# Kernel tuning notes

Hardware: AMD Instinct MI355X
Metric: run time of the kernel (lower is better)

## Reference

```python
"""Two-layer hybrid streaming-encoder trunk (chunk-causal).

Layer 0 (even): macaron half-step SwiGLU -> parallel head groups
  [A: Conformer convolution module | B: forgetting attention (FoX) with QK-norm]
  sharing one combined input projection and one output projection -> macaron half-step SwiGLU.
Layer 1 (odd): macaron half-step SwiGLU -> C: short gated convolution mixer
  (y = W_out(B * conv3(C * h))) -> macaron half-step SwiGLU.

Input  x: (BATCH, SEQ, D_MODEL) float32
Output  : (BATCH, SEQ, D_MODEL) float32
"""
import math
import jax, jax.numpy as jnp
from jax import lax
import numpy as np

D_MODEL = 1024
BATCH = 8
SEQ = 4096
DEPTH = 2

D_FF = 2816
FFN_RES = 0.5
D_CONV = D_MODEL // 2
CONV_A_WIDTH = 31
N_HEADS_B = 8
HEAD_DIM = 64
D_ATTN = N_HEADS_B * HEAD_DIM
Q_BLOCK = 128
CONV_C_WIDTH = 3
D_SHORT = D_MODEL
N_EVEN = (DEPTH + 1) // 2
N_ODD = DEPTH // 2
D_IN_EVEN = 2 * D_CONV + 3 * D_ATTN + N_HEADS_B
D_IN_ODD = 3 * D_SHORT
EPS = 1e-6


def rmsnorm(x, g):
    xf = x.astype(jnp.float32)
    y = xf * lax.rsqrt(jnp.mean(xf * xf, axis=-1, keepdims=True) + EPS)
    return (y * g.astype(jnp.float32)).astype(x.dtype)


def swiglu(x, w_gate, w_up, w_down):
    return (jax.nn.silu(x @ w_gate) * (x @ w_up)) @ w_down


def causal_depthwise_conv(x, w):
    k_width = w.shape[0]
    return lax.conv_general_dilated(
        x, w[:, None, :].astype(x.dtype), window_strides=(1,),
        padding=[(k_width - 1, 0)],
        dimension_numbers=("NWC", "WIO", "NWC"),
        feature_group_count=x.shape[-1])


def forgetting_attention(q, k, v, log_f):
    b, s_len, h, dh = q.shape
    nb = s_len // Q_BLOCK
    scale = 1.0 / math.sqrt(dh)
    cum = jnp.cumsum(log_f, axis=1).transpose(0, 2, 1)
    qh = q.transpose(0, 2, 1, 3)
    kh = k.transpose(0, 2, 1, 3)
    vh = v.transpose(0, 2, 1, 3)
    q_blocks = qh.reshape(b, h, nb, Q_BLOCK, dh).transpose(2, 0, 1, 3, 4)
    f_blocks = cum.reshape(b, h, nb, Q_BLOCK).transpose(2, 0, 1, 3)
    q_pos = jnp.arange(s_len).reshape(nb, Q_BLOCK)
    k_pos = jnp.arange(s_len)

    def block(args):
        qi, fi, pi = args
        logits = jnp.einsum("bhqd,bhkd->bhqk", qi, kh,
                            preferred_element_type=jnp.float32) * scale
        logits = logits + fi[..., None] - cum[:, :, None, :]
        logits = jnp.where(k_pos[None, :] <= pi[:, None], logits, -jnp.inf)
        p = jax.nn.softmax(logits, axis=-1)
        return jnp.einsum("bhqk,bhkd->bhqd", p.astype(vh.dtype), vh)

    o = lax.map(block, (q_blocks, f_blocks, q_pos))
    return o.transpose(1, 0, 3, 2, 4).reshape(b, s_len, h * dh)


def even_mixer(h, w_in, b_f, conv_w, conv_b, conv_norm, q_norm, k_norm, w_out):
    b, s_len, _ = h.shape
    z = h @ w_in
    splits = np.cumsum([D_CONV, D_CONV, D_ATTN, D_ATTN, D_ATTN]).tolist()
    u, g, q, k, v, f_logit = jnp.split(z, splits, axis=-1)
    a = u * jax.nn.sigmoid(g)
    a = causal_depthwise_conv(a, conv_w) + conv_b
    a = jax.nn.silu(rmsnorm(a, conv_norm))
    q = rmsnorm(q.reshape(b, s_len, N_HEADS_B, HEAD_DIM), q_norm)
    k = rmsnorm(k.reshape(b, s_len, N_HEADS_B, HEAD_DIM), k_norm)
    v = v.reshape(b, s_len, N_HEADS_B, HEAD_DIM)
    log_f = jax.nn.log_sigmoid(f_logit.astype(jnp.float32) + b_f.astype(jnp.float32))
    o = forgetting_attention(q, k, v, log_f)
    return jnp.concatenate([a, o.astype(a.dtype)], axis=-1) @ w_out


def odd_mixer(h, w_in, conv_w, w_out):
    z = h @ w_in
    gate_b, gate_c, hh = jnp.split(z, 3, axis=-1)
    y = gate_b * causal_depthwise_conv(gate_c * hh, conv_w)
    return y @ w_out


def setup_inputs(seed: int = 0) -> dict:
    key = jax.random.key(seed)
    ks = iter(jax.random.split(key, 32))
    f32 = jnp.float32

    def nrm(shape, fan_in):
        return jax.random.normal(next(ks), shape, f32) * (fan_in ** -0.5)

    def gain(shape):
        return 1.0 + 0.02 * jax.random.normal(next(ks), shape, f32)

    return {
        "x": jax.random.normal(next(ks), (BATCH, SEQ, D_MODEL), f32),
        "ffn1_norm": gain((DEPTH, D_MODEL)),
        "ffn1_w_gate": nrm((DEPTH, D_MODEL, D_FF), D_MODEL),
        "ffn1_w_up": nrm((DEPTH, D_MODEL, D_FF), D_MODEL),
        "ffn1_w_down": nrm((DEPTH, D_FF, D_MODEL), D_FF),
        "mix_norm": gain((DEPTH, D_MODEL)),
        "ffn2_norm": gain((DEPTH, D_MODEL)),
        "ffn2_w_gate": nrm((DEPTH, D_MODEL, D_FF), D_MODEL),
        "ffn2_w_up": nrm((DEPTH, D_MODEL, D_FF), D_MODEL),
        "ffn2_w_down": nrm((DEPTH, D_FF, D_MODEL), D_FF),
        "ev_w_in": nrm((N_EVEN, D_MODEL, D_IN_EVEN), D_MODEL),
        "ev_b_f": jax.random.uniform(next(ks), (N_EVEN, N_HEADS_B), f32, 1.0, 5.0),
        "ev_conv_w": nrm((N_EVEN, CONV_A_WIDTH, D_CONV), CONV_A_WIDTH),
        "ev_conv_b": 0.01 * jax.random.normal(next(ks), (N_EVEN, D_CONV), f32),
        "ev_conv_norm": gain((N_EVEN, D_CONV)),
        "ev_q_norm": gain((N_EVEN, HEAD_DIM)),
        "ev_k_norm": gain((N_EVEN, HEAD_DIM)),
        "ev_w_out": nrm((N_EVEN, D_CONV + D_ATTN, D_MODEL), D_CONV + D_ATTN),
        "od_w_in": nrm((N_ODD, D_MODEL, D_IN_ODD), D_MODEL),
        "od_conv_w": nrm((N_ODD, CONV_C_WIDTH, D_SHORT), CONV_C_WIDTH),
        "od_w_out": nrm((N_ODD, D_SHORT, D_MODEL), D_SHORT),
    }


def reference(x, ffn1_norm, ffn1_w_gate, ffn1_w_up, ffn1_w_down, mix_norm,
              ffn2_norm, ffn2_w_gate, ffn2_w_up, ffn2_w_down,
              ev_w_in, ev_b_f, ev_conv_w, ev_conv_b, ev_conv_norm, ev_q_norm,
              ev_k_norm, ev_w_out, od_w_in, od_conv_w, od_w_out):
    for layer in range(DEPTH):
        x = x + FFN_RES * swiglu(rmsnorm(x, ffn1_norm[layer]), ffn1_w_gate[layer],
                                 ffn1_w_up[layer], ffn1_w_down[layer])
        h = rmsnorm(x, mix_norm[layer])
        if layer % 2 == 0:
            i = layer // 2
            x = x + even_mixer(h, ev_w_in[i], ev_b_f[i], ev_conv_w[i], ev_conv_b[i],
                               ev_conv_norm[i], ev_q_norm[i], ev_k_norm[i], ev_w_out[i])
        else:
            i = layer // 2
            x = x + odd_mixer(h, od_w_in[i], od_conv_w[i], od_w_out[i])
        x = x + FFN_RES * swiglu(rmsnorm(x, ffn2_norm[layer]), ffn2_w_gate[layer],
                                 ffn2_w_up[layer], ffn2_w_down[layer])
    return x
```

## Files before the change

### kernel.hip

```cpp
#include <hip/hip_runtime.h>
#include <hip/hip_cooperative_groups.h>
#include <cstdio>
#include <cstdint>
#include <cmath>
namespace cg = cooperative_groups;
namespace pg8 {
#define PG8_LAS __attribute__((address_space(3)))
typedef unsigned short bf16_t;
typedef short bf16x8 __attribute__((ext_vector_type(8)));
typedef float f32x4 __attribute__((ext_vector_type(4)));
typedef unsigned u32x4 __attribute__((ext_vector_type(4)));
constexpr int BM = 256, BK = 64, HALF = 128, HTB = HALF * BK * 2  , STAGE_BYTES = 8 * HTB, NXCD = 8;
#ifndef PG8_WGM
#define PG8_WGM 8
#endif
constexpr int WGM = PG8_WGM;

__host__ __device__ __forceinline__ int lds_byte(int r, int c) { const int st = (r >> 4) * 2 + (c >> 5), rr = r & 15, cc = c & 31, ob = rr * 64 + cc * 2; return st * 1024 + (ob ^ (((ob >> 9) & 1) << 5)); }
__host__ __device__ __forceinline__ void stage_rc(int b, int& R, int& C) { const int st = b / 1024, sb = b % 1024, swz = sb ^ (((sb >> 9) & 1) << 5); R = (st >> 1) * 16 + swz / 64; C = (st & 1) * 32 + (swz % 64) / 2; }
__host__ __device__ __forceinline__ int perm32(int rho) { const int n = rho >> 4, i = rho & 15; return 8 * (i >> 2) + 4 * n + (i & 3); }

struct Unit { int pm, pn; };
struct Gemm { const bf16_t* A; const bf16_t* Bt; int M, N, K; };

struct StaticOrder {
    int nM, nN, nwg, G, c;
    __host__ __device__ void init(int M, int N, int G_, int c_) { nM = M / BM; nN = N / BM; nwg = nM * nN; G = G_; c = c_; }
    __host__ __device__ bool next(int i, Unit& u) const {
        const long L = (long)i * G + c; if (L >= nwg) return false;
        int wgid = (int)L; { const int q = nwg / NXCD, r = nwg % NXCD, xcd = wgid % NXCD, off = wgid / NXCD; wgid = (xcd < r ? xcd * (q + 1) : r * (q + 1) + (xcd - r) * q) + off; }
        const int nig = WGM * nN, gid = wgid / nig, fm = gid * WGM, gsz = (nM - fm) < WGM ? (nM - fm) : WGM;
        u.pm = fm + ((wgid % nig) % gsz); u.pn = (wgid % nig) / gsz; return true;
    }
    __device__ __forceinline__ void a_ready(const Unit&) const {}
    __device__ __forceinline__ void done(const Unit&) const {}
};

__device__ __forceinline__ unsigned cvt_pk_bf16(float lo, float hi) { unsigned r; asm volatile("v_cvt_pk_bf16_f32 %0, %1, %2" : "=v"(r) : "v"(lo), "v"(hi)); return r; }
typedef float f32x2 __attribute__((ext_vector_type(2)));
constexpr float RMS_EPS = 1e-6f;
constexpr float LOG2E = 1.4426950408889634f;
__device__ __forceinline__ float rstd_row(const float* ssp, int row, int fq) {
    const f32x4 v = *(const f32x4*)(ssp + (size_t)row * 16 + fq * 4);
    float s = (v[0] + v[1]) + (v[2] + v[3]);
    s += __shfl_xor(s, 16); s += __shfl_xor(s, 32);
    return __builtin_amdgcn_rsqf(s * (1.0f / 1024.0f) + RMS_EPS);
}
constexpr int RTAB_OFF = STAGE_BYTES + 1024, RT_MAX = 14;
template <class Sched> __device__ __forceinline__ void rtab_fill(PG8_LAS unsigned char* lds, const float* ssp, const Sched& S) {
    PG8_LAS float* rtab = (PG8_LAS float*)(lds + RTAB_OFF); Unit u; const int tid = threadIdx.x;
    for (int i = 0; i < RT_MAX && S.next(i, u); ++i) { const int r = tid >> 1, hf = tid & 1;
        const f32x4* p = (const f32x4*)(ssp + (size_t)(u.pm * BM + r) * 16 + hf * 8); const f32x4 a = p[0], b = p[1];
        float s = ((a[0] + a[1]) + (a[2] + a[3])) + ((b[0] + b[1]) + (b[2] + b[3])); s += __shfl_xor(s, 1);
        if (hf == 0) rtab[i * BM + r] = __builtin_amdgcn_rsqf(s * (1.0f / 1024.0f) + RMS_EPS); }
}
__device__ __forceinline__ void rstd_rows(const float* ssp, int row0, int fq, float (&rs)[2][4], int ui, int lrow0, PG8_LAS unsigned char* lds) {
    if (ui < RT_MAX) { const PG8_LAS float* rtab = (const PG8_LAS float*)(lds + RTAB_OFF) + ui * BM + lrow0;
#pragma unroll
        for (int ai = 0; ai < 2; ++ai)
#pragma unroll
            for (int m = 0; m < 4; ++m) rs[ai][m] = rtab[ai * HALF + m * 16];
        return; }
    f32x4 v[2][4];
#pragma unroll
    for (int ai = 0; ai < 2; ++ai)
#pragma unroll
        for (int m = 0; m < 4; ++m) v[ai][m] = *(const f32x4*)(ssp + (size_t)(row0 + ai * HALF + m * 16) * 16 + fq * 4);
#pragma unroll
    for (int ai = 0; ai < 2; ++ai)
#pragma unroll
        for (int m = 0; m < 4; ++m) { float s = (v[ai][m][0] + v[ai][m][1]) + (v[ai][m][2] + v[ai][m][3]); s += __shfl_xor(s, 16); s += __shfl_xor(s, 32); rs[ai][m] = __builtin_amdgcn_rsqf(s * (1.0f / 1024.0f) + RMS_EPS); }
}
__device__ __forceinline__ void store16_wt(const __amdgpu_buffer_rsrc_t rsrc, unsigned byte_off, const u32x4 v) { __builtin_amdgcn_raw_buffer_store_b128(v, rsrc, byte_off, 0, 16); }
__device__ __forceinline__ float sigmoid_f(float x) { return __builtin_amdgcn_rcpf(1.0f + __builtin_amdgcn_exp2f(-x * LOG2E)); }
__device__ __forceinline__ float silu_f(float x) { return x * sigmoid_f(x); }
__device__ __forceinline__ u32x4 pack8(const f32x4 a, const f32x4 b) { u32x4 w; w.x = cvt_pk_bf16(a[0], a[1]); w.y = cvt_pk_bf16(a[2], a[3]); w.z = cvt_pk_bf16(b[0], b[1]); w.w = cvt_pk_bf16(b[2], b[3]); return w; }

struct EpiSwiglu {
    static constexpr bool PERM = true, AFTER_DRAIN = false;
    bf16_t* H; const float* ssp; int ldh;
    template <class Sched> __device__ __forceinline__ void phase_prologue(PG8_LAS unsigned char* lds, const Sched& S) const { rtab_fill(lds, ssp, S); }
    __device__ __forceinline__ void operator()(const f32x4 (&acc)[2][2][4][2], const Unit& u, int wr, int wc, int fr, int fq, int ui, PG8_LAS unsigned char* lds) const {
        const int row0 = u.pm * BM + wr * 64 + fr, col0 = u.pn * HALF + wc * 32 + 8 * fq;
        float rsv[2][4]; rstd_rows(ssp, row0, fq, rsv, ui, wr * 64 + fr, lds);
        const __amdgpu_buffer_rsrc_t hrs = __builtin_amdgcn_make_buffer_rsrc(H, 0, 0x7fffffff, 0x00020000);
#pragma unroll
        for (int ai = 0; ai < 2; ++ai)
#pragma unroll
            for (int m = 0; m < 4; ++m) {
                const int row = row0 + ai * HALF + m * 16; const float rs = rsv[ai][m];
                f32x4 h[2]; const float nrs = -rs * LOG2E, irr = __builtin_amdgcn_rcpf(rs * rs);
                const f32x4 irr4 = (f32x4){irr, irr, irr, irr};
#pragma unroll
                for (int n = 0; n < 2; ++n) { const f32x4 g = acc[ai][0][m][n], up = acc[ai][1][m][n]; const f32x4 t = g * nrs; f32x4 e;
#pragma unroll
                    for (int j = 0; j < 4; ++j) e[j] = __builtin_amdgcn_exp2f(t[j]);
                    const f32x4 d = __builtin_elementwise_fma(e, irr4, irr4); f32x4 r;
#pragma unroll
                    for (int j = 0; j < 4; ++j) r[j] = __builtin_amdgcn_rcpf(d[j]);
                    h[n] = (g * up) * r; }
                store16_wt(hrs, (unsigned)(row * ldh + col0) * 2u, pack8(h[0], h[1]));
            }
    }
};
template <bool FINAL> struct EpiResid {
    static constexpr bool PERM = true, AFTER_DRAIN = false;
    float* xout; bf16_t* xb; float* ssp; float alpha;
    template <class Sched> __device__ __forceinline__ void phase_prologue(PG8_LAS unsigned char*, const Sched&) const {}
    __device__ __forceinline__ void operator()(const f32x4 (&acc)[2][2][4][2], const Unit& u, int wr, int wc, int fr, int fq, int ui, PG8_LAS unsigned char* lds) const {
        const int row0 = u.pm * BM + wr * 64 + fr, col0 = u.pn * BM + wc * 32 + 8 * fq;
        const __amdgpu_buffer_rsrc_t xrs = __builtin_amdgcn_make_buffer_rsrc(xb, 0, 0x7fffffff, 0x00020000);
        u32x4 xv[8][2];
#pragma unroll
        for (int it = 0; it < 8; ++it) { const size_t off = (size_t)(row0 + (it >> 2) * HALF + (it & 3) * 16) * 1024 + col0; xv[it][0] = *(const u32x4*)(xb + off); xv[it][1] = *(const u32x4*)(xb + off + HALF); }
#pragma unroll
        for (int it = 0; it < 8; ++it) {
            const int ai = it >> 2, m = it & 3;
            const int row = row0 + ai * HALF + m * 16; const size_t off = (size_t)row * 1024 + col0; f32x4 sq = (f32x4){0.f, 0.f, 0.f, 0.f};
#pragma unroll
            for (int bj = 0; bj < 2; ++bj) {
                const u32x4 xw = xv[it][bj];
                const f32x4 a0 = (f32x4){__uint_as_float(xw.x << 16), __uint_as_float(xw.x & 0xffff0000u), __uint_as_float(xw.y << 16), __uint_as_float(xw.y & 0xffff0000u)};
                const f32x4 a1 = (f32x4){__uint_as_float(xw.z << 16), __uint_as_float(xw.z & 0xffff0000u), __uint_as_float(xw.w << 16), __uint_as_float(xw.w & 0xffff0000u)};
                const f32x4 v0 = a0 + acc[ai][bj][m][0] * alpha, v1 = a1 + acc[ai][bj][m][1] * alpha;
                if constexpr (FINAL) { __builtin_nontemporal_store(v0, (f32x4*)(xout + off + bj * HALF)); __builtin_nontemporal_store(v1, (f32x4*)(xout + off + bj * HALF + 4)); }
                else {
                    store16_wt(xrs, (unsigned)(off + bj * HALF) * 2u, pack8(v0, v1));
                    sq = __builtin_elementwise_fma(v0, v0, sq); sq = __builtin_elementwise_fma(v1, v1, sq); }
            }
            if constexpr (!FINAL) { float s = (sq[0] + sq[1]) + (sq[2] + sq[3]); s += __shfl_xor(s, 16); s += __shfl_xor(s, 32); if (fq == 0) ssp[(size_t)row * 16 + u.pn * 4 + wc] = s; }
        }
    }
};
struct EpiEvenIn {
    static constexpr bool PERM = true, AFTER_DRAIN = false;
    bf16_t* QK; bf16_t* VA; float* LF; const float* ssp; const float* qg; const float* kg; const float* bfp;
    template <class Sched> __device__ __forceinline__ void phase_prologue(PG8_LAS unsigned char* lds, const Sched& S) const { rtab_fill(lds, ssp, S); }
    __device__ __forceinline__ void operator()(const f32x4 (&acc)[2][2][4][2], const Unit& u, int wr, int wc, int fr, int fq, int ui, PG8_LAS unsigned char* lds) const {
        const int row0 = u.pm * BM + wr * 64 + fr; const int pn = u.pn;
        float rsv[2][4]; rstd_rows(ssp, row0, fq, rsv, ui, wr * 64 + fr, lds);
        if (pn < 4) {
            const int col0 = 512 + pn * HALF + wc * 32 + 8 * fq;
#pragma unroll
            for (int ai = 0; ai < 2; ++ai)
#pragma unroll
                for (int m = 0; m < 4; ++m) { const int row = row0 + ai * HALF + m * 16; const float rs = rsv[ai][m]; f32x4 h[2];
#pragma unroll
                    for (int n = 0; n < 2; ++n) { const f32x4 uu = acc[ai][0][m][n] * rs, g = acc[ai][1][m][n] * rs;
#pragma unroll
                        for (int j = 0; j < 4; ++j) h[n][j] = uu[j] * sigmoid_f(g[j]); }
                    *(u32x4*)(VA + (size_t)row * 1024 + col0) = pack8(h[0], h[1]); }
        } else if (pn < 8) {
            const bool isk = pn >= 6; const int head = 4 * (pn & 1) + wc; const float* gp = isk ? kg : qg; const float post = isk ? 1.0f : 0.125f * LOG2E;
            f32x4 gn[2][2];
#pragma unroll
            for (int bj = 0; bj < 2; ++bj)
#pragma unroll
                for (int n = 0; n < 2; ++n) gn[bj][n] = *(const f32x4*)(gp + 32 * bj + 8 * fq + 4 * n) * post;
            const int col0 = (isk ? 512 : 0) + head * 64 + 8 * fq;
#pragma unroll
            for (int ai = 0; ai < 2; ++ai)
#pragma unroll
                for (int m = 0; m < 4; ++m) { const int row = row0 + ai * HALF + m * 16; const float rs = rsv[ai][m]; f32x4 v[2][2]; float s = 0.f;
#pragma unroll
                    for (int bj = 0; bj < 2; ++bj)
#pragma unroll
                        for (int n = 0; n < 2; ++n) { v[bj][n] = acc[ai][bj][m][n] * rs; s += (v[bj][n][0] * v[bj][n][0] + v[bj][n][1] * v[bj][n][1]) + (v[bj][n][2] * v[bj][n][2] + v[bj][n][3] * v[bj][n][3]); }
                    s += __shfl_xor(s, 16); s += __shfl_xor(s, 32);
                    const float hr = __builtin_amdgcn_rsqf(s * (1.0f / 64.0f) + RMS_EPS);
#pragma unroll
                    for (int bj = 0; bj < 2; ++bj) *(u32x4*)(QK + (size_t)row * 1024 + col0 + 32 * bj) = pack8(v[bj][0] * hr * gn[bj][0], v[bj][1] * hr * gn[bj][1]); }
        } else if (pn < 10) {
            const int col0 = (pn - 8) * BM + wc * 32 + 8 * fq;
#pragma unroll
            for (int ai = 0; ai < 2; ++ai)
#pragma unroll
                for (int m = 0; m < 4; ++m) { const int row = row0 + ai * HALF + m * 16; const float rs = rsv[ai][m];
#pragma unroll
                    for (int bj = 0; bj < 2; ++bj) *(u32x4*)(VA + (size_t)row * 1024 + col0 + bj * HALF) = pack8(acc[ai][bj][m][0] * rs, acc[ai][bj][m][1] * rs); }
        } else {
// ... 475 lines not shown
  #define ENDW(tt) do{ if((tt)+3<NT){WAIT_BAR(2);} else if((tt)+2<NT){WAIT_BAR(1);} else {WAIT_BAR(0);} }while(0)
  for(;t+1<NT;t+=2){
    STEP(pB0,pB1,pA0,pA1,t,(t+3<NT),(t+1<NT),(t+1<NT));       ENDW(t);   RESC(); ROT();
    STEP(pA0,pA1,pB0,pB1,t+1,(t+4<NT),(t+2<NT),(t+2<NT));     ENDW(t+1); RESC(); ROT();
  }
  STEP(pB0,pB1,pA0,pA1,NT-1,false,false,false); RESC();
  { float sacc=pB0[0]+pB0[1]; _Pragma("unroll") for(int r=2;r<16;++r)sacc+=pB0[r]; _Pragma("unroll") for(int r=0;r<16;++r)sacc+=pB1[r]; l_reg+=sacc;
    pw0=(u32x4){PKW(pB0,0),PKW(pB0,2),PKW(pB0,4),PKW(pB0,6)};pw1=(u32x4){PKW(pB0,8),PKW(pB0,10),PKW(pB0,12),PKW(pB0,14)};pw2=(u32x4){PKW(pB1,0),PKW(pB1,2),PKW(pB1,4),PKW(pB1,6)};pw3=(u32x4){PKW(pB1,8),PKW(pB1,10),PKW(pB1,12),PKW(pB1,14)};
    SBAR(); pv(o,vb0+sl_cur,PAF(0),PAF(1),PAF(2),PAF(3)); }
  #undef PKW
  #undef PAF
  #undef VFR
  #undef PIN
  #undef MX3
  #undef GAPA
  #undef GAPB
  #undef EX
  #undef VRD
  #undef KRD
  #undef STEP
  #undef ENDW
  {auto rr=__builtin_amdgcn_permlane32_swap(__float_as_uint(l_reg),__float_as_uint(l_reg),false,false);l_reg=__uint_as_float(rr[0])+__uint_as_float(rr[1]);}
  if(hi==0)wsf[32+r32]=l_reg;asm volatile("s_waitcnt lgkmcnt(0)":::"memory");
  float rli[16];
  #pragma unroll
  for(int r=0;r<16;++r)rli[r]=__builtin_amdgcn_rcpf(wsf[32+crow(r,hi)]);
  bf16*Ow=O+(rowbase+q0+wid*QBLK)*DM+h*D;
  { bf16*stg=(bf16*)(shm+LDS_OST)+wid*2048;
    #pragma unroll
    for(int r=0;r<16;++r){const int orow=crow(r,hi);
      #pragma unroll
      for(int d0=0;d0<2;++d0)stg[orow*64+d0*32+r32]=__float2bfloat16(o[d0][r]*rli[r]);}
    asm volatile("s_waitcnt lgkmcnt(0)":::"memory");
    #pragma unroll
    for(int i=0;i<4;++i){const int row=i*8+(lane>>3),ch=lane&7; const u32x4 v=*(const u32x4*)(stg+row*64+ch*8); ATTN_STORE16(Ow+(long)row*DM+ch*8,v);} }
  asm volatile("s_waitcnt lgkmcnt(0)\n\ts_barrier":::"memory");
  #undef DMA_K
  #undef DMA_V
  #undef BFRAG
  #undef AFRAG
  #undef ABLD
  #undef SETB
  #undef CMASK
  #undef START
  #undef RESC
  #undef ROT
}
constexpr int ATTN_LDS_BYTES=LDS_BYTES;
#undef SBAR
#undef WAIT_BAR
}
constexpr int NWAVES = 8;
constexpr int TOK = 8 * 4096, DM = 1024, DFF = 2816, SEQL = 4096;
constexpr int N_GU = 2 * DFF, N_EVIN = 2816  , N_ODIN = 3072;
constexpr size_t MiB = 1u << 20;
constexpr size_t GU_BYTES = (size_t)N_GU * DM * 2, DN_BYTES = (size_t)DM * DFF * 2;
constexpr size_t WS_WGU = 2 * MiB;
constexpr size_t WS_WDN = WS_WGU + 4 * GU_BYTES;
constexpr size_t WS_WEVIN = WS_WDN + 4 * DN_BYTES;
constexpr size_t WS_WEVOUT = WS_WEVIN + (size_t)N_EVIN * DM * 2;
constexpr size_t WS_WODIN = WS_WEVOUT + (size_t)DM * DM * 2;
constexpr size_t WS_WODOUT = WS_WODIN + (size_t)N_ODIN * DM * 2;
constexpr size_t WS_WEND = WS_WODOUT + (size_t)DM * DM * 2;
static_assert(WS_WEND <= 88 * MiB, "weights");
constexpr size_t WS_SSP = 88 * MiB;
constexpr size_t WS_LF = 90 * MiB, WS_FC = 91 * MiB;
constexpr size_t WS_FC8 = 92 * MiB;
constexpr size_t WS_XB = 96 * MiB;
constexpr size_t WS_H = 160 * MiB;
constexpr size_t WS_QK = 160 * MiB, WS_VA = 224 * MiB, WS_CAT = 288 * MiB;
constexpr size_t WS_END = 352 * MiB;
constexpr int LDS_BYTES = 147456;
constexpr int MISC_OFF = 131072 + 320;
constexpr size_t WS_CTL = 0, CTL_ZERO_BYTES = 65536; constexpr int CW_BAR = 4096; constexpr int CW_QUEUE = 8192;
constexpr int N_PHASES = 16;

#define GAS __attribute__((address_space(1)))
#define LAS __attribute__((address_space(3)))
typedef unsigned short bf16;
typedef unsigned v4u __attribute__((ext_vector_type(4)));
typedef float f32x4 __attribute__((ext_vector_type(4)));
#define LDS_WAIT() asm volatile("s_waitcnt lgkmcnt(0)" ::: "memory")
__device__ __forceinline__ unsigned pk2(float lo, float hi) { return pg8::cvt_pk_bf16(lo, hi); }
__device__ __forceinline__ float bf_lo(unsigned w) { return __uint_as_float(w << 16); }
__device__ __forceinline__ float bf_hi(unsigned w) { return __uint_as_float(w & 0xffff0000u); }
__device__ __forceinline__ float wave_sum(float v) {
#pragma unroll
    for (int o = 1; o < 64; o <<= 1) v += __shfl_xor(v, o);
    return v;
}

struct Args { const float* in[21]; float* out; unsigned char* ws; int ph_lo, ph_hi; };
struct P0Item { const float* src; const float* gain; bf16* dst; int N, col0, nvalid, K, drow0, k0; };
__device__ __forceinline__ void p0_load(const P0Item& d, f32x4 (&v)[8], int lane) {
    const int kr = lane >> 3, c4 = (lane & 7) * 4;
#pragma unroll
    for (int i = 0; i < 8; ++i) { const int kk = 8 * i + kr; v[i] = (f32x4){0.f, 0.f, 0.f, 0.f};
        if (c4 < d.nvalid) { v[i] = __builtin_nontemporal_load((const f32x4*)(d.src + (size_t)(d.k0 + kk) * d.N + d.col0 + c4)); if (d.gain) v[i] = v[i] * d.gain[d.k0 + kk]; } }
}
__device__ __forceinline__ void p0_store(const P0Item& d, const f32x4 (&v)[8], LAS float* scr, int lane) {
    const int kr = lane >> 3, c4 = (lane & 7) * 4;
#pragma unroll
    for (int i = 0; i < 8; ++i) { LAS float* s = scr + (8 * i + kr) * 33 + c4; s[0] = v[i][0]; s[1] = v[i][1]; s[2] = v[i][2]; s[3] = v[i][3]; }
    LDS_WAIT(); asm volatile("" ::: "memory");
    const int c8 = lane & 7;
#pragma unroll
    for (int j = 0; j < 4; ++j) { const int n = (lane >> 3) + 8 * j; const LAS float* s = scr + (8 * c8) * 33 + n;
// ... 32 lines not shown
    r -= I_ODIN;
    { const int nbn = DM / 32, kb = r / nbn, nb = r % nbn;
        d.src = A.in[20]; d.N = DM; d.col0 = 32 * nb; d.dst = (bf16*)(ws + WS_WODOUT); d.drow0 = 32 * nb; d.k0 = 64 * kb; return d; }
}

constexpr int P0_EARLY = I_GU + I_DN, SHADOW_N = P0_NITEMS - P0_EARLY, SHADOW_PER_SEAM = 256 * (NWAVES - 1);
__device__ __forceinline__ int early_item_id(int j) { return j < I_GU ? j : 4 * I_GU + (j - I_GU); }
__device__ __forceinline__ int shadow_item_id(int j) {
    constexpr int B0 = 4 * I_GU + 4 * I_DN;
    if (j < I_EVIN) return B0 + j; j -= I_EVIN;
    if (j < I_OUT) return B0 + I_EVIN + j; j -= I_OUT;
    if (j < I_GU) return I_GU + j; j -= I_GU;
    if (j < I_DN) return 4 * I_GU + I_DN + j; j -= I_DN;
    if (j < I_GU) return 2 * I_GU + j; j -= I_GU;
    if (j < I_DN) return 4 * I_GU + 2 * I_DN + j; j -= I_DN;
    if (j < I_ODIN) return B0 + I_EVIN + I_OUT + j; j -= I_ODIN;
    if (j < I_OUT) return B0 + I_EVIN + I_OUT + I_ODIN + j; j -= I_OUT;
    if (j < I_GU) return 3 * I_GU + j; j -= I_GU;
    return 4 * I_GU + 3 * I_DN + j;
}
static_assert(I_EVIN <= 1 * SHADOW_PER_SEAM && I_EVIN + I_OUT <= 4 * SHADOW_PER_SEAM && I_EVIN + I_OUT + I_GU <= 5 * SHADOW_PER_SEAM && I_EVIN + I_OUT + I_GU + I_DN <= 6 * SHADOW_PER_SEAM &&
              I_EVIN + I_OUT + 2 * I_GU + I_DN <= 7 * SHADOW_PER_SEAM && I_EVIN + I_OUT + 2 * I_GU + 2 * I_DN <= 8 * SHADOW_PER_SEAM && I_EVIN + I_OUT + 2 * I_GU + 2 * I_DN + I_ODIN <= 9 * SHADOW_PER_SEAM &&
              I_EVIN + 2 * I_OUT + 2 * I_GU + 2 * I_DN + I_ODIN <= 11 * SHADOW_PER_SEAM && I_EVIN + 2 * I_OUT + 3 * I_GU + 2 * I_DN + I_ODIN <= 12 * SHADOW_PER_SEAM && SHADOW_N <= 13 * SHADOW_PER_SEAM, "shadow conversion deadlines");
__device__ __forceinline__ void p0_prologue(const Args& A, LAS unsigned char* lds, int gw, int NGW, int wave, int lane, bool deferred) {
    LAS float* scr = (LAS float*)(lds + wave * 16384);
    unsigned char* ws = A.ws;
    { const int NIT = deferred ? P0_EARLY : P0_NITEMS;
#define P0_ID(i_) (deferred ? early_item_id(i_) : (i_))
      int it = gw; P0Item d; f32x4 v[8];
      if (it < NIT) { d = p0_decode(A, P0_ID(it)); p0_load(d, v, lane); }
      while (it < NIT) { const int nit = it + NGW; P0Item dn = d; f32x4 vn[8];
#pragma unroll
          for (int i = 0; i < 8; ++i) vn[i] = v[i];
          if (nit < NIT) { dn = p0_decode(A, P0_ID(nit)); p0_load(dn, vn, lane); }
          p0_store(d, v, scr, lane); d = dn;
#pragma unroll
          for (int i = 0; i < 8; ++i) v[i] = vn[i];
          it = nit; }
#undef P0_ID
    }
    const float* x = A.in[0]; bf16* XB = (bf16*)(ws + WS_XB); float* ssp = (float*)(ws + WS_SSP);
    for (int m = gw; m < TOK; m += NGW) {
        const f32x4* xr = (const f32x4*)(x + (size_t)m * DM) + lane; f32x4 v[4]; float s = 0.f;
#pragma unroll
        for (int j = 0; j < 4; ++j) { v[j] = __builtin_nontemporal_load(xr + 64 * j); s += (v[j].x * v[j].x + v[j].y * v[j].y) + (v[j].z * v[j].z + v[j].w * v[j].w); }
        s = wave_sum(s);
        unsigned long long* o8 = (unsigned long long*)(XB + (size_t)m * DM) + lane;
#pragma unroll
        for (int j = 0; j < 4; ++j) o8[64 * j] = (unsigned long long)pk2(v[j].x, v[j].y) | ((unsigned long long)pk2(v[j].z, v[j].w) << 32);
        if (lane < 16) ssp[(size_t)m * 16 + lane] = (lane == 0) ? s : 0.f;
    }
}

__device__ __forceinline__ void prep_even(const Args& A, LAS unsigned char* lds, int vcu, int G, int tid, int wave, int lane) {
    unsigned char* ws = A.ws;
    if (wave == 0 && vcu < 64) {
        const int gw = vcu; const f32x4* lf4 = (const f32x4*)((const float*)(ws + WS_LF) + (size_t)gw * SEQL) + lane * 16; f32x4 v[16];
#pragma unroll
        for (int i = 0; i < 16; ++i) v[i] = lf4[i];
        float run = 0.f;
#pragma unroll
        for (int i = 0; i < 16; ++i) { v[i].x += run; v[i].y += v[i].x; v[i].z += v[i].y; v[i].w += v[i].z; run = v[i].w; }
        float incl = run;
#pragma unroll
        for (int o = 1; o < 64; o <<= 1) { const float t = __shfl_up(incl, o); if (lane >= o) incl += t; }
        const float base = incl - run;
        f32x4* fc4 = (f32x4*)((float*)(ws + WS_FC) + (size_t)gw * SEQL) + lane * 16; v4u* f8 = (v4u*)((unsigned long long*)(ws + WS_FC8) + (size_t)gw * SEQL) + lane * 32;
#pragma unroll
        for (int i = 0; i < 16; ++i) { f32x4 bb = (v[i] + base) * (-pg8::LOG2E); fc4[i] = bb; unsigned lo_[4], hi_[4];
#pragma unroll
            for (int j = 0; j < 4; ++j) { const float x = bb[j]; const unsigned h_ = pk2(x, 0.f) & 0xffffu; const float r1 = x - __uint_as_float(h_ << 16); const unsigned d_ = pk2(r1, 0.f) & 0xffffu;
                const float r2 = r1 - __uint_as_float(d_ << 16); const unsigned l_ = pk2(r2, 0.f) & 0xffffu; lo_[j] = h_ | (d_ << 16); hi_[j] = l_ | 0x3F800000u; }
            f8[2 * i] = (v4u){lo_[0], hi_[0], lo_[1], hi_[1]}; f8[2 * i + 1] = (v4u){lo_[2], hi_[2], lo_[3], hi_[3]}; }
    }
    const bf16* VA = (const bf16*)(ws + WS_VA); bf16* CAT = (bf16*)(ws + WS_CAT);
    const float* cw = A.in[12]; const float* cb = A.in[13]; const float* cn = A.in[14];
    const int cp = tid & 255, th = tid >> 8;
    typedef float f32x2p __attribute__((ext_vector_type(2)));
    f32x2p wk[31];
#pragma unroll
    for (int k = 0; k < 31; ++k) wk[k] = *(const f32x2p*)(cw + k * 512 + 2 * cp);
    const float b0 = cb[2 * cp], b1 = cb[2 * cp + 1], g0 = cn[2 * cp], g1 = cn[2 * cp + 1];
    LAS unsigned* tile = (LAS unsigned*)lds;
    typedef float f32x2w __attribute__((ext_vector_type(2)));
    LAS f32x2w* outb = (LAS f32x2w*)(lds + 62 * 1024);
    LAS float* red = (LAS float*)(lds + 62 * 1024 + 65536);
    LAS float* rst = red + 128;
#define CONV_LOAD(tl_, buf) do { const int row0_ = (tl_) * 32, t0_ = row0_ & (SEQL - 1); _Pragma("unroll") for (int k_ = 0; k_ < 8; ++k_) { const int c_ = tid + k_ * NWAVES * 64; const int r_ = c_ >> 6, ch_ = c_ & 63; buf[k_] = (v4u){0u, 0u, 0u, 0u}; \
        if (c_ < 62 * 64 && t0_ + r_ - 30 >= 0) buf[k_] = *(const v4u*)(VA + (size_t)(row0_ + r_ - 30) * 1024 + 512 + ch_ * 8); } } while (0)
#define CONV_STORE(buf) do { _Pragma("unroll") for (int k_ = 0; k_ < 8; ++k_) { const int c_ = tid + k_ * NWAVES * 64; if (c_ < 62 * 64) *(LAS v4u*)(tile + (c_ >> 6) * 256 + (c_ & 63) * 4) = buf[k_]; } } while (0)
    v4u cur[8]; int tl = vcu; if (tl < TOK / 32) CONV_LOAD(tl, cur);
    while (tl < TOK / 32) {
        const int row0 = tl * 32;
        CONV_STORE(cur);
        __syncthreads();
        const int tn = tl + G; if (tn < TOK / 32) CONV_LOAD(tn, cur);
#pragma unroll 1
        for (int g = 0; g < 2; ++g) {
            f32x2p av[8];
#pragma unroll
            for (int j = 0; j < 8; ++j) av[j] = (f32x2p){b0, b1};
            const LAS unsigned* tp = tile + (th * 16 + g * 8) * 256 + cp;
#pragma unroll
            for (int i = 0; i < 38; ++i) { const unsigned w = tp[i * 256]; const f32x2p xv = (f32x2p){bf_lo(w), bf_hi(w)};
#pragma unroll
                for (int j = 0; j < 8; ++j) { const int k = i - j; if (k >= 0 && k < 31) av[j] = __builtin_elementwise_fma(wk[k], xv, av[j]); } }
// ... 145 lines not shown

#ifndef ATTN_V2
#define ATTN_V2 1
#endif
#if ATTN_V2
#define ATTN_CALL(b_, h_, qb_) attn_body::attn_unit<40>((b_), (h_), (qb_), (const attn_body::bf16*)QK, (const attn_body::bf16*)QK + 512, (const attn_body::bf16*)VA, (attn_body::bf16*)CAT + 512, (const attn_body::u32x4*)(ws + WS_FC8) + (size_t)((b_) * 8 + (h_)) * (SEQL / 2), js_, (char*)lds_raw)
#else
#define ATTN_CALL(b_, h_, qb_) do { (void)js_; att::attn_unit((b_), (h_), (qb_), QK, VA, CAT, FC, (char*)lds_raw); } while (0)
#endif
#ifndef MK_COOP
#define MK_COOP 1
#endif
__global__ void __launch_bounds__(NWAVES * 64, 2) trunk_fwd(Args args) {
    extern __shared__ __attribute__((aligned(16))) unsigned char lds_raw[];
    LAS unsigned char* lds = (LAS unsigned char*)lds_raw;
    cg::grid_group grid = cg::this_grid();
    const int tid = threadIdx.x, lane = tid & 63, wave = __builtin_amdgcn_readfirstlane(tid >> 6);
    const int G = gridDim.x; const int bx = blockIdx.x; const int vcu = (G % 8 == 0) ? (bx % 8) * (G / 8) + bx / 8 : bx;
    unsigned char* ws = args.ws;
    bf16* XB = (bf16*)(ws + WS_XB); bf16* HB = (bf16*)(ws + WS_H); float* ssp = (float*)(ws + WS_SSP);
    bf16* QK = (bf16*)(ws + WS_QK); bf16* VA = (bf16*)(ws + WS_VA); bf16* CAT = (bf16*)(ws + WS_CAT);
    const int lo = args.ph_lo, hi = args.ph_hi;
    volatile LAS unsigned* MISC = (volatile LAS unsigned*)(lds + MISC_OFF);
    if (tid < 32) MISC[tid] = 0u;
    __syncthreads();
    XcdBarrier bar = xcd_barrier_post((unsigned*)(ws + WS_CTL) + CW_BAR, MISC + 8);
#ifndef PH_MASK
#define PH_MASK 0xFFFF
#endif
#define IN(k) ((((PH_MASK) >> (k)) & 1) && lo <= (k) && (k) < hi)
#ifndef DUP_PHASE
#define DUP_PHASE -1
#endif
#ifndef DUP_MASK
#define DUP_MASK 0
#endif
#define REP(k) for (int rep_ = 0; rep_ < ((((DUP_MASK) >> (k)) & 1) ? 2 : 1); ++rep_)
#ifndef SYNC_EXTRA
#define SYNC_EXTRA 0
#endif
#define SEAM(k) do { if (IN(k) && IN((k) + 1)) { if ((k) == 0) grid.sync(); else xcd_barrier_shadow(bar, args, lds, (k), bx, wave, lane, deferred); for (int e_ = 0; e_ < ((k) == 1 ? SYNC_EXTRA : 0); ++e_) xcd_barrier(bar); } } while (0)
#define GEMM_GU(w) do { pg8::Gemm g{XB, (const bf16*)(ws + WS_WGU + (size_t)(w) * GU_BYTES), TOK, N_GU, DM}; pg8::StaticOrder S; S.init(TOK, N_GU, G, bx); \
        pg8::EpiSwiglu E{HB, ssp, DFF}; pg8::gemm_phase<pg8::EpiSwiglu, pg8::StaticOrder, true, true>(lds, g, S, E); } while (0)
#define GEMM_DN(w, FIN) do { pg8::Gemm g{HB, (const bf16*)(ws + WS_WDN + (size_t)(w) * DN_BYTES), TOK, DM, DFF}; pg8::StaticOrder S; S.init(TOK, DM, G, bx); \
        pg8::EpiResid<FIN> E{args.out, XB, ssp, 0.5f}; pg8::gemm_phase<pg8::EpiResid<FIN>, pg8::StaticOrder, true, true>(lds, g, S, E); } while (0)
#define GEMM_OUT(ASRC, WOFF) do { pg8::Gemm g{ASRC, (const bf16*)(ws + (WOFF)), TOK, DM, DM}; pg8::StaticOrder S; S.init(TOK, DM, G, bx); \
        pg8::EpiResid<false> E{args.out, XB, ssp, 1.0f}; pg8::gemm_phase<pg8::EpiResid<false>, pg8::StaticOrder, true, true>(lds, g, S, E); } while (0)

    const bool deferred = (G == 256) && lo == 0 && hi == N_PHASES;
    if (IN(0)) REP(0) { p0_prologue(args, lds, vcu * NWAVES + wave, G * NWAVES, wave, lane, deferred); } SEAM(0);
    if (IN(1)) { GEMM_GU(0); if ((DUP_PHASE) == 1) GEMM_GU(0); } SEAM(1);
    if (IN(2)) { GEMM_DN(0, false); } SEAM(2);
    if (IN(3)) REP(3) { pg8::Gemm g{XB, (const bf16*)(ws + WS_WEVIN), TOK, N_EVIN, DM}; pg8::StaticOrder S; S.init(TOK, N_EVIN, G, bx);
        pg8::EpiEvenIn E{QK, VA, (float*)(ws + WS_LF), ssp, args.in[15], args.in[16], args.in[11]}; pg8::gemm_phase<pg8::EpiEvenIn, pg8::StaticOrder, true, true>(lds, g, S, E); } SEAM(3);
    if (IN(4)) REP(4) { prep_even(args, lds, vcu, G, tid, wave, lane); } SEAM(4);
    if (IN(5)) REP(5) { const float* FC = (const float*)(ws + WS_FC);
        float qkb; { float a = fabsf(args.in[15][lane]), b = fabsf(args.in[16][lane]);
#pragma unroll
            for (int o = 1; o < 64; o <<= 1) { a = fmaxf(a, __shfl_xor(a, o)); b = fmaxf(b, __shfl_xor(b, o)); }
            qkb = __uint_as_float(__builtin_amdgcn_readfirstlane(__float_as_uint(64.0f * 0.125f * pg8::LOG2E * a * b * 1.01f))); }
        unsigned* qctr = (unsigned*)(ws + WS_CTL) + CW_QUEUE; const int nq = (G >= 8) ? 8 : 1; const int myq = bx % nq;
        for (int qi = 0; qi < nq; ++qi) { const int q = (myq + qi) % nq;
          for (;;) {
            if (tid == 0) MISC[16] = atomicAdd(qctr + 64 * q, 1u);
            __syncthreads(); const int un = (int)MISC[16]; __syncthreads();
            if (un >= 1024 / nq) break;
            int bh, qb; if (nq == 8) { qb = 15 - (un >> 3); bh = q * 8 + (un & 7); } else { qb = 15 - (un >> 6); bh = un & 63; }
            int js_ = 0;
#if ATTN_V2
            { const float* fcr = FC + (size_t)bh * SEQL; const int ntile = 4 * qb + 4; const float ref = fcr[256 * qb]; int ln_ = threadIdx.x & 63; asm volatile("" : "+v"(ln_));
              const bool c = (ln_ < ntile - 4) && (ref - fcr[64 * ln_ + 63] > 2.0f * qkb + 40.0f);
              js_ = (int)__builtin_popcountll(__ballot(c)) & ~1; js_ = __builtin_amdgcn_readfirstlane(js_); }
#endif
            ATTN_CALL(bh >> 3, bh & 7, qb); } } } SEAM(5);
    if (IN(6)) GEMM_OUT(CAT, WS_WEVOUT); SEAM(6);
    if (IN(7)) GEMM_GU(1); SEAM(7);
    if (IN(8)) GEMM_DN(1, false); SEAM(8);
    if (IN(9)) GEMM_GU(2); SEAM(9);
    if (IN(10)) GEMM_DN(2, false); SEAM(10);
    if (IN(11)) REP(11) { pg8::Gemm g{XB, (const bf16*)(ws + WS_WODIN), TOK, N_ODIN, DM}; pg8::StaticOrder S; S.init(TOK, N_ODIN, G, bx);
        pg8::EpiOddIn E{VA  , QK  , ssp}; pg8::gemm_phase<pg8::EpiOddIn, pg8::StaticOrder, true, true>(lds, g, S, E); } SEAM(11);
    if (IN(12)) REP(12) { conv_odd(args, vcu, G, tid); } SEAM(12);
    if (IN(13)) GEMM_OUT(CAT  , WS_WODOUT); SEAM(13);
    if (IN(14)) GEMM_GU(3); SEAM(14);
    if (IN(15)) GEMM_DN(3, true);
#undef IN
#undef SEAM
}

extern "C" void kernel_launch(void* const* d_in, const int* in_sizes, int n_in, void* d_out, int out_size, void* d_ws, size_t ws_size, hipStream_t stream) {
    static int grid = 0;
    if (grid == 0) {
        if (n_in != 21 || in_sizes[0] != TOK * DM || out_size != TOK * DM || ws_size < WS_END) { fprintf(stderr, "kernel_launch: unexpected shapes (n_in %d, in0 %d, out %d, ws %zu); nothing launched\n", n_in, n_in > 0 ? in_sizes[0] : -1, out_size, ws_size); grid = -1; return; }
        int dev = 0, cus = 0, per_cu = 0;
        if (hipGetDevice(&dev) != hipSuccess || hipDeviceGetAttribute(&cus, hipDeviceAttributeMultiprocessorCount, dev) != hipSuccess) { grid = -1; return; }
        if (hipFuncSetAttribute((const void*)trunk_fwd, hipFuncAttributeMaxDynamicSharedMemorySize, LDS_BYTES) != hipSuccess) { fprintf(stderr, "kernel_launch: hipFuncSetAttribute failed\n"); grid = -1; return; }
        if (hipOccupancyMaxActiveBlocksPerMultiprocessor(&per_cu, (const void*)trunk_fwd, NWAVES * 64, LDS_BYTES) != hipSuccess || per_cu < 1) { fprintf(stderr, "kernel_launch: occupancy query says %d\n", per_cu); per_cu = 1; }
        (void)hipGetLastError();
        grid = cus * 1;
    }
    if (grid < 0) return;
    if (hipMemsetAsync((char*)d_ws + WS_CTL, 0, CTL_ZERO_BYTES, stream) != hipSuccess) { fprintf(stderr, "kernel_launch: memset failed\n"); return; }
    Args a{};
    for (int i = 0; i < 21; ++i) a.in[i] = (const float*)d_in[i];
    a.out = (float*)d_out; a.ws = (unsigned char*)d_ws;
#if MK_COOP
    a.ph_lo = 0; a.ph_hi = N_PHASES;
// ... 8 lines not shown
```

Baseline: 2.716 ms.

## Split forget-gate projection out of even input GEMM into small MFMA pass

The even-layer input GEMM width drops from 2816 to 2560 columns, so the padded tile holding the 8 forget-gate logits is no longer computed. Those 8 columns are instead produced by a dedicated MFMA routine that stages the gain-scaled gate weights in LDS, applies the per-row RMS scale and bias, and writes log-sigmoid values to LF. This removes a mostly wasted 256-column GEMM tile, at the cost of another pass that rereads the normalized activations. Separately, the buffer-resource stores in the SwiGLU and residual epilogues are replaced with plain global vector stores.

```diff
diff --git a/kernel.hip b/kernel.hip
--- a/kernel.hip
+++ b/kernel.hip
@@ -71,7 +71,6 @@
 #pragma unroll
         for (int m = 0; m < 4; ++m) { float s = (v[ai][m][0] + v[ai][m][1]) + (v[ai][m][2] + v[ai][m][3]); s += __shfl_xor(s, 16); s += __shfl_xor(s, 32); rs[ai][m] = __builtin_amdgcn_rsqf(s * (1.0f / 1024.0f) + RMS_EPS); }
 }
-__device__ __forceinline__ void store16_wt(const __amdgpu_buffer_rsrc_t rsrc, unsigned byte_off, const u32x4 v) { __builtin_amdgcn_raw_buffer_store_b128(v, rsrc, byte_off, 0, 16); }
 __device__ __forceinline__ float sigmoid_f(float x) { return __builtin_amdgcn_rcpf(1.0f + __builtin_amdgcn_exp2f(-x * LOG2E)); }
 __device__ __forceinline__ float silu_f(float x) { return x * sigmoid_f(x); }
 __device__ __forceinline__ u32x4 pack8(const f32x4 a, const f32x4 b) { u32x4 w; w.x = cvt_pk_bf16(a[0], a[1]); w.y = cvt_pk_bf16(a[2], a[3]); w.z = cvt_pk_bf16(b[0], b[1]); w.w = cvt_pk_bf16(b[2], b[3]); return w; }
@@ -83,7 +82,6 @@
     __device__ __forceinline__ void operator()(const f32x4 (&acc)[2][2][4][2], const Unit& u, int wr, int wc, int fr, int fq, int ui, PG8_LAS unsigned char* lds) const {
         const int row0 = u.pm * BM + wr * 64 + fr, col0 = u.pn * HALF + wc * 32 + 8 * fq;
         float rsv[2][4]; rstd_rows(ssp, row0, fq, rsv, ui, wr * 64 + fr, lds);
-        const __amdgpu_buffer_rsrc_t hrs = __builtin_amdgcn_make_buffer_rsrc(H, 0, 0x7fffffff, 0x00020000);
 #pragma unroll
         for (int ai = 0; ai < 2; ++ai)
 #pragma unroll
@@ -99,7 +97,7 @@
 #pragma unroll
                     for (int j = 0; j < 4; ++j) r[j] = __builtin_amdgcn_rcpf(d[j]);
                     h[n] = (g * up) * r; }
-                store16_wt(hrs, (unsigned)(row * ldh + col0) * 2u, pack8(h[0], h[1]));
+                *(u32x4*)(H + (size_t)row * ldh + col0) = pack8(h[0], h[1]);
             }
     }
 };
@@ -109,7 +107,6 @@
     template <class Sched> __device__ __forceinline__ void phase_prologue(PG8_LAS unsigned char*, const Sched&) const {}
     __device__ __forceinline__ void operator()(const f32x4 (&acc)[2][2][4][2], const Unit& u, int wr, int wc, int fr, int fq, int ui, PG8_LAS unsigned char* lds) const {
         const int row0 = u.pm * BM + wr * 64 + fr, col0 = u.pn * BM + wc * 32 + 8 * fq;
-        const __amdgpu_buffer_rsrc_t xrs = __builtin_amdgcn_make_buffer_rsrc(xb, 0, 0x7fffffff, 0x00020000);
         u32x4 xv[8][2];
 #pragma unroll
         for (int it = 0; it < 8; ++it) { const size_t off = (size_t)(row0 + (it >> 2) * HALF + (it & 3) * 16) * 1024 + col0; xv[it][0] = *(const u32x4*)(xb + off); xv[it][1] = *(const u32x4*)(xb + off + HALF); }
@@ -125,7 +122,7 @@
                 const f32x4 v0 = a0 + acc[ai][bj][m][0] * alpha, v1 = a1 + acc[ai][bj][m][1] * alpha;
                 if constexpr (FINAL) { __builtin_nontemporal_store(v0, (f32x4*)(xout + off + bj * HALF)); __builtin_nontemporal_store(v1, (f32x4*)(xout + off + bj * HALF + 4)); }
                 else {
-                    store16_wt(xrs, (unsigned)(off + bj * HALF) * 2u, pack8(v0, v1));
+                    *(u32x4*)(xb + off + bj * HALF) = pack8(v0, v1);
                     sq = __builtin_elementwise_fma(v0, v0, sq); sq = __builtin_elementwise_fma(v1, v1, sq); }
             }
             if constexpr (!FINAL) { float s = (sq[0] + sq[1]) + (sq[2] + sq[3]); s += __shfl_xor(s, 16); s += __shfl_xor(s, 32); if (fq == 0) ssp[(size_t)row * 16 + u.pn * 4 + wc] = s; }
@@ -707,7 +704,7 @@
 }
 constexpr int NWAVES = 8;
 constexpr int TOK = 8 * 4096, DM = 1024, DFF = 2816, SEQL = 4096;
-constexpr int N_GU = 2 * DFF, N_EVIN = 2816  , N_ODIN = 3072;
+constexpr int N_GU = 2 * DFF, N_EVIN = 2560  , N_ODIN = 3072;
 constexpr size_t MiB = 1u << 20;
 constexpr size_t GU_BYTES = (size_t)N_GU * DM * 2, DN_BYTES = (size_t)DM * DFF * 2;
 constexpr size_t WS_WGU = 2 * MiB;
@@ -846,6 +843,39 @@
     }
 }
 
+__device__ __forceinline__ void forget_mfma(const Args& A, LAS unsigned char* lds, int vcu, int G, int tid, int wave, int lane) {
+    typedef short bf16x8f __attribute__((ext_vector_type(8))); typedef float f32x16f __attribute__((ext_vector_type(16)));
+    constexpr int WP = 1032;
+    unsigned char* ws = A.ws; LAS bf16* Wt = (LAS bf16*)lds; LAS float* rsl = (LAS float*)(lds + 8 * WP * 2) + wave * 32;
+    { const float* W = A.in[10]; const float* gain = A.in[5];
+      for (int k = tid; k < DM; k += NWAVES * 64) { const f32x4 a = *(const f32x4*)(W + (size_t)k * 2568 + 2560), b = *(const f32x4*)(W + (size_t)k * 2568 + 2564); const float g = gain[k];
+          Wt[0 * WP + k] = (bf16)(pk2(a.x * g, 0.f) & 0xffffu); Wt[1 * WP + k] = (bf16)(pk2(a.y * g, 0.f) & 0xffffu); Wt[2 * WP + k] = (bf16)(pk2(a.z * g, 0.f) & 0xffffu); Wt[3 * WP + k] = (bf16)(pk2(a.w * g, 0.f) & 0xffffu);
+          Wt[4 * WP + k] = (bf16)(pk2(b.x * g, 0.f) & 0xffffu); Wt[5 * WP + k] = (bf16)(pk2(b.y * g, 0.f) & 0xffffu); Wt[6 * WP + k] = (bf16)(pk2(b.z * g, 0.f) & 0xffffu); Wt[7 * WP + k] = (bf16)(pk2(b.w * g, 0.f) & 0xffffu); } }
+    __syncthreads();
+    const bf16* XB = (const bf16*)(ws + WS_XB); const float* ssp = (const float*)(ws + WS_SSP); float* LF = (float*)(ws + WS_LF); const float* bfp = A.in[11];
+    const int r32 = lane & 31, hi = lane >> 5;
+    for (int task = wave * G + vcu; task < TOK / 32; task += G * NWAVES) {
+        const int row0 = task * 32;
+        if (lane < 32) { const f32x4* p = (const f32x4*)(ssp + (size_t)(row0 + lane) * 16); const f32x4 a = p[0], b = p[1], c = p[2], d = p[3];
+            const float s = (((a[0] + a[1]) + (a[2] + a[3])) + ((b[0] + b[1]) + (b[2] + b[3]))) + (((c[0] + c[1]) + (c[2] + c[3])) + ((d[0] + d[1]) + (d[2] + d[3])));
+            rsl[lane] = __builtin_amdgcn_rsqf(s * (1.0f / 1024.0f) + pg8::RMS_EPS); }
+        f32x16f acc = f32x16f{};
+        const bf16* xrow = XB + (size_t)(row0 + r32) * DM + 8 * hi; const LAS bf16* wrow = Wt + (r32 & 7) * WP + 8 * hi;
+#pragma unroll 1
+        for (int s0 = 0; s0 < 64; s0 += 16) { bf16x8f a[16];
+#pragma unroll
+            for (int j = 0; j < 16; ++j) a[j] = *(const bf16x8f*)(xrow + 16 * (s0 + j));
+#pragma unroll
+            for (int j = 0; j < 16; ++j) { bf16x8f b = *(const LAS bf16x8f*)(wrow + 16 * (s0 + j)); if (r32 >= 8) b = bf16x8f{};
+                acc = __builtin_amdgcn_mfma_f32_32x32x16_bf16(a[j], b, acc, 0, 0, 0); } }
+        LDS_WAIT();
+        if (r32 < 8) { const float bb = bfp[r32];
+#pragma unroll
+            for (int r = 0; r < 16; ++r) { const int rr = (r & 3) + 8 * (r >> 2) + 4 * hi, row = row0 + rr; const float z = acc[r] * rsl[rr] + bb;
+                LF[(size_t)((row >> 12) * 8 + r32) * SEQL + (row & (SEQL - 1))] = fminf(z, 0.f) - log1pf(__expf(-fabsf(z))); } }
+        LDS_WAIT(); asm volatile("" ::: "memory");
+    }
+}
 __device__ __forceinline__ void prep_even(const Args& A, LAS unsigned char* lds, int vcu, int G, int tid, int wave, int lane) {
     unsigned char* ws = A.ws;
     if (wave == 0 && vcu < 64) {
@@ -1097,7 +1127,8 @@
     if (IN(1)) { GEMM_GU(0); if ((DUP_PHASE) == 1) GEMM_GU(0); } SEAM(1);
     if (IN(2)) { GEMM_DN(0, false); } SEAM(2);
     if (IN(3)) REP(3) { pg8::Gemm g{XB, (const bf16*)(ws + WS_WEVIN), TOK, N_EVIN, DM}; pg8::StaticOrder S; S.init(TOK, N_EVIN, G, bx);
-        pg8::EpiEvenIn E{QK, VA, (float*)(ws + WS_LF), ssp, args.in[15], args.in[16], args.in[11]}; pg8::gemm_phase<pg8::EpiEvenIn, pg8::StaticOrder, true, true>(lds, g, S, E); } SEAM(3);
+        pg8::EpiEvenIn E{QK, VA, (float*)(ws + WS_LF), ssp, args.in[15], args.in[16], args.in[11]}; pg8::gemm_phase<pg8::EpiEvenIn, pg8::StaticOrder, true, true>(lds, g, S, E);
+        forget_mfma(args, lds, vcu, G, tid, wave, lane); } SEAM(3);
     if (IN(4)) REP(4) { prep_even(args, lds, vcu, G, tid, wave, lane); } SEAM(4);
     if (IN(5)) REP(5) { const float* FC = (const float*)(ws + WS_FC);
         float qkb; { float a = fabsf(args.in[15][lane]), b = fabsf(args.in[16][lane]);
```

New measurement: 2.664 ms (median of 2 runs). About the same (-1.9%).
